# Optimization experiments

Hardware: AMD Instinct MI355X
Metric: run time of the kernel (lower is better)

Reference implementation:

```python
"""Hybrid decoder block (DEPTH layers) with parallel, gated token mixers.

Each layer: pre-RMSNorm -> ONE combined input projection whose columns are split among
  (A) native sparse attention (NSA): shared queries, separate K/V for compressed-block,
      selected-block (top-k, gathered) and sliding-window (banded) branches, per-head sigmoid
      branch gates, partial rotary (first quarter of each head dim, theta = 500000);
  (B) multi-scale causal pooling mixer (PoolFormer style): 4 channel groups, trailing means over
      2/4/8/16 positions minus the token, per-group linear map, per-channel scale;
  plus per-channel merge-gate logits for both branches.
Each branch is projected to D_MODEL, merged by sigmoid gates, one output projection, residual add;
then pre-RMSNorm squared-ReLU MLP with residual add. One final RMSNorm.

Input  x: (BATCH, SEQ, D_MODEL) float32
Output  : (BATCH, SEQ, D_MODEL)
"""
import jax, jax.numpy as jnp
from jax import lax
import numpy as np

D_MODEL = 1024
BATCH = 8
SEQ = 4096
DEPTH = 1

N_HEADS = 8
HEAD_DIM = 64
N_KV = 2
GROUP = N_HEADS // N_KV
ROT_DIM = HEAD_DIM // 4
ROPE_THETA = 500000.0
CMP_BLOCK = 32
CMP_STRIDE = 16
CMP_HIDDEN = 4 * HEAD_DIM
SEL_BLOCK = 64
SEL_TOPK = 16
WINDOW = 512
Q_BLOCK = 128
N_NSA_BRANCHES = 3
ATTN_WIDTH = N_HEADS * HEAD_DIM
KV_WIDTH = N_KV * HEAD_DIM
POOL_WIDTH = 512
POOL_WINDOWS = (2, 4, 8, 16)
POOL_GROUP = POOL_WIDTH // len(POOL_WINDOWS)
D_FF = 4 * D_MODEL
IN_SIZES = (ATTN_WIDTH, 6 * KV_WIDTH, N_NSA_BRANCHES * N_HEADS, POOL_WIDTH, 2 * D_MODEL)
IN_WIDTH = sum(IN_SIZES)
EPS = 1e-6
NEG_INF = -1e30
FORCE_SCORE = 1e4


def rms_norm(x, g):
    xf = x.astype(jnp.float32)
    y = xf * lax.rsqrt(jnp.mean(xf * xf, axis=-1, keepdims=True) + EPS)
    return (y * g.astype(jnp.float32)).astype(x.dtype)


def rope(x, pos):
    inv = ROPE_THETA ** (-jnp.arange(0, ROT_DIM, 2, dtype=jnp.float32) / ROT_DIM)
    ang = pos.astype(jnp.float32)[:, None] * inv
    cos, sin = jnp.cos(ang), jnp.sin(ang)
    xr = x[..., :ROT_DIM].astype(jnp.float32)
    x1, x2 = xr[..., :ROT_DIM // 2], xr[..., ROT_DIM // 2:]
    rot = jnp.concatenate([x1 * cos - x2 * sin, x2 * cos + x1 * sin], axis=-1)
    return jnp.concatenate([rot.astype(x.dtype), x[..., ROT_DIM:]], axis=-1)


def masked_softmax(s, mask):
    s = jnp.where(mask, s.astype(jnp.float32), NEG_INF)
    e = jnp.exp(s - jnp.max(s, axis=-1, keepdims=True)) * mask
    return e / jnp.maximum(jnp.sum(e, axis=-1, keepdims=True), 1e-30)


def cmp_to_sel_matrix(S):
    n_cmp = (S - CMP_BLOCK) // CMP_STRIDE + 1
    n_sel = S // SEL_BLOCK
    cs = np.arange(n_cmp)[:, None] * CMP_STRIDE
    js = np.arange(n_sel)[None, :] * SEL_BLOCK
    ov = np.clip(np.minimum(cs + CMP_BLOCK, js + SEL_BLOCK) - np.maximum(cs, js), 0, None)
    return jnp.asarray((ov / CMP_STRIDE).astype(np.float32))


def compress_blocks(k, pe, w1, w2):
    B, G, S, dh = k.shape
    ratio = CMP_BLOCK // CMP_STRIDE
    chunks = k.reshape(B, G, S // CMP_STRIDE, CMP_STRIDE, dh)
    n_cmp = S // CMP_STRIDE - ratio + 1
    blocks = jnp.concatenate([chunks[:, :, j:j + n_cmp] for j in range(ratio)], axis=3)
    flat = (blocks + pe).reshape(B, G, n_cmp, CMP_BLOCK * dh)
    return jax.nn.gelu(flat @ w1) @ w2


def nsa_attention(q_flat, kv_flat, gate_logits, pe_k, pe_v, ck_w1, ck_w2, cv_w1, cv_w2):
    B, S, _ = q_flat.shape
    dt = q_flat.dtype
    scale = HEAD_DIM ** -0.5
    t = jnp.arange(S)
    q = rope(q_flat.reshape(B, S, N_KV, GROUP, HEAD_DIM).transpose(0, 2, 3, 1, 4), t)

    def kv_heads(a):
        return a.reshape(B, S, N_KV, HEAD_DIM).transpose(0, 2, 1, 3)

    kc, vc, ks, vs, kw, vw = [kv_heads(a) for a in jnp.split(kv_flat, 6, axis=-1)]
    ks = rope(ks, t)
    kw = rope(kw, t)

    n_cmp = (S - CMP_BLOCK) // CMP_STRIDE + 1
    pos_c = jnp.arange(n_cmp) * CMP_STRIDE + CMP_BLOCK - 1
    k_cmp = rope(compress_blocks(kc, pe_k, ck_w1, ck_w2), pos_c)
    v_cmp = compress_blocks(vc, pe_v, cv_w1, cv_w2)
    s = jnp.einsum('bgrsd,bgcd->bgrsc', q, k_cmp) * scale
    p_cmp = masked_softmax(s, pos_c[None, :] <= t[:, None])
    o_cmp = jnp.einsum('bgrsc,bgcd->bgrsd', p_cmp.astype(dt), v_cmp)

    n_sel = S // SEL_BLOCK
    top = min(SEL_TOPK, n_sel)
    imp = jnp.einsum('bgrsc,cj->bgsj', p_cmp, cmp_to_sel_matrix(S))
    blk = jnp.arange(n_sel)[None, :]
    cur = (t // SEL_BLOCK)[:, None]
    imp = jnp.where(blk > cur, -FORCE_SCORE, imp)
    imp = jnp.where((blk == 0) | (blk == cur) | (blk == cur - 1), FORCE_SCORE, imp)
    _, sel_idx = lax.top_k(imp, top)

    nq = S // Q_BLOCK
    q_blocks = q.reshape(B, N_KV, GROUP, nq, Q_BLOCK, HEAD_DIM).transpose(3, 0, 1, 2, 4, 5)
    idx_blocks = sel_idx.reshape(B, N_KV, nq, Q_BLOCK, top).transpose(2, 0, 1, 3, 4)
    ks_blk = ks.reshape(B, N_KV, n_sel, SEL_BLOCK, HEAD_DIM)
    vs_blk = vs.reshape(B, N_KV, n_sel, SEL_BLOCK, HEAD_DIM)
    pad = ((0, 0), (0, 0), (WINDOW, 0), (0, 0))
    kw_pad = jnp.pad(kw, pad)
    vw_pad = jnp.pad(vw, pad)
    bi = jnp.arange(B)[:, None, None, None]
    gi = jnp.arange(N_KV)[None, :, None, None]
    offs = jnp.arange(SEL_BLOCK)
    band = WINDOW + Q_BLOCK

    def step(args):
        i, qb, ib = args
        qpos = i * Q_BLOCK + jnp.arange(Q_BLOCK)
        k_sel = ks_blk[bi, gi, ib].reshape(B, N_KV, Q_BLOCK, top * SEL_BLOCK, HEAD_DIM)
        v_sel = vs_blk[bi, gi, ib].reshape(B, N_KV, Q_BLOCK, top * SEL_BLOCK, HEAD_DIM)
        kpos = (ib[..., None] * SEL_BLOCK + offs).reshape(B, N_KV, Q_BLOCK, top * SEL_BLOCK)
        s_sel = jnp.einsum('bgrqd,bgqkd->bgrqk', qb, k_sel) * scale
        p_sel = masked_softmax(s_sel, (kpos <= qpos[:, None])[:, :, None])
        o_sel = jnp.einsum('bgrqk,bgqkd->bgrqd', p_sel.astype(dt), v_sel)
        k_win = lax.dynamic_slice_in_dim(kw_pad, i * Q_BLOCK, band, axis=2)
        v_win = lax.dynamic_slice_in_dim(vw_pad, i * Q_BLOCK, band, axis=2)
        wpos = i * Q_BLOCK - WINDOW + jnp.arange(band)
        dist = qpos[:, None] - wpos[None, :]
        wmask = (dist >= 0) & (dist < WINDOW) & (wpos >= 0)[None, :]
        s_win = jnp.einsum('bgrqd,bgkd->bgrqk', qb, k_win) * scale
        p_win = masked_softmax(s_win, wmask)
        o_win = jnp.einsum('bgrqk,bgkd->bgrqd', p_win.astype(dt), v_win)
        return o_sel, o_win

    o_sel, o_win = lax.map(step, (jnp.arange(nq), q_blocks, idx_blocks))
    o_sel = o_sel.transpose(1, 2, 3, 0, 4, 5).reshape(B, N_KV, GROUP, S, HEAD_DIM)
    o_win = o_win.transpose(1, 2, 3, 0, 4, 5).reshape(B, N_KV, GROUP, S, HEAD_DIM)

    g = jax.nn.sigmoid(gate_logits).reshape(B, S, N_NSA_BRANCHES, N_KV, GROUP).transpose(2, 0, 3, 4, 1)[..., None]
    o = g[0] * o_cmp + g[1] * o_sel + g[2] * o_win
    return o.transpose(0, 3, 1, 2, 4).reshape(B, S, ATTN_WIDTH)


def pool_mixer(u, w_pool, pool_scale):
    B, S, _ = u.shape
    uf = u.astype(jnp.float32)
    csp = jnp.concatenate([jnp.zeros((B, 1, POOL_WIDTH), jnp.float32), jnp.cumsum(uf, axis=1)], axis=1)
    t = jnp.arange(S)
    outs = []
    for gidx, w in enumerate(POOL_WINDOWS):
        lo, hi = gidx * POOL_GROUP, (gidx + 1) * POOL_GROUP
        c = csp[..., lo:hi]
        lower = jnp.concatenate([jnp.zeros((B, w - 1, POOL_GROUP), jnp.float32), c[:, :S - w + 1]], axis=1)
        cnt = jnp.minimum(t + 1, w).astype(jnp.float32)[:, None]
        outs.append((c[:, 1:] - lower) / cnt - uf[..., lo:hi])
    pooled = jnp.stack(outs, axis=2).astype(u.dtype)
    mixed = jnp.einsum('bsgc,gcd->bsgd', pooled, w_pool).reshape(B, S, POOL_WIDTH)
    return mixed * pool_scale


def hybrid_layer(x, norm_mix, w_in, cmp_pe_k, cmp_pe_v, cmp_k_w1, cmp_k_w2, cmp_v_w1, cmp_v_w2,
                 w_branch_attn, pool_w, pool_scale, w_branch_pool, w_out, norm_mlp, w_ff1, w_ff2):
    h = rms_norm(x, norm_mix)
    proj = h @ w_in
    q_flat, kv_flat, g_attn, u_pool, g_merge = jnp.split(proj, np.cumsum(IN_SIZES)[:-1].tolist(), axis=-1)
    a = nsa_attention(q_flat, kv_flat, g_attn, cmp_pe_k, cmp_pe_v, cmp_k_w1, cmp_k_w2, cmp_v_w1, cmp_v_w2) @ w_branch_attn
    b = pool_mixer(u_pool, pool_w, pool_scale) @ w_branch_pool
    ga, gb = jnp.split(jax.nn.sigmoid(g_merge), 2, axis=-1)
    x = x + (ga * a + gb * b) @ w_out
    h = rms_norm(x, norm_mlp)
    return x + jnp.square(jax.nn.relu(h @ w_ff1)) @ w_ff2


def setup_inputs(seed: int = 0) -> dict:
    key = jax.random.key(seed)
    ks = jax.random.split(key, 20)
    f32 = jnp.float32

    def nrm(k, shape, fan_in):
        return jax.random.normal(k, shape, f32) * (fan_in ** -0.5)

    def gain(k, shape):
        return 1.0 + 0.05 * jax.random.normal(k, shape, f32)

    L = DEPTH
    return {
        "x": jax.random.normal(ks[0], (BATCH, SEQ, D_MODEL), f32),
        "norm_mix": gain(ks[1], (L, D_MODEL)),
        "w_in": nrm(ks[2], (L, D_MODEL, IN_WIDTH), D_MODEL),
        "cmp_pe_k": 0.02 * jax.random.normal(ks[3], (L, CMP_BLOCK, HEAD_DIM), f32),
        "cmp_pe_v": 0.02 * jax.random.normal(ks[4], (L, CMP_BLOCK, HEAD_DIM), f32),
        "cmp_k_w1": nrm(ks[5], (L, CMP_BLOCK * HEAD_DIM, CMP_HIDDEN), CMP_BLOCK * HEAD_DIM),
        "cmp_k_w2": nrm(ks[6], (L, CMP_HIDDEN, HEAD_DIM), CMP_HIDDEN),
        "cmp_v_w1": nrm(ks[7], (L, CMP_BLOCK * HEAD_DIM, CMP_HIDDEN), CMP_BLOCK * HEAD_DIM),
        "cmp_v_w2": nrm(ks[8], (L, CMP_HIDDEN, HEAD_DIM), CMP_HIDDEN),
        "w_branch_attn": nrm(ks[9], (L, ATTN_WIDTH, D_MODEL), ATTN_WIDTH),
        "pool_w": nrm(ks[10], (L, len(POOL_WINDOWS), POOL_GROUP, POOL_GROUP), POOL_GROUP),
        "pool_scale": 1.0 + 0.1 * jax.random.normal(ks[11], (L, POOL_WIDTH), f32),
        "w_branch_pool": nrm(ks[12], (L, POOL_WIDTH, D_MODEL), POOL_WIDTH),
        "w_out": nrm(ks[13], (L, D_MODEL, D_MODEL), D_MODEL),
        "norm_mlp": gain(ks[14], (L, D_MODEL)),
        "w_ff1": nrm(ks[15], (L, D_MODEL, D_FF), D_MODEL),
        "w_ff2": nrm(ks[16], (L, D_FF, D_MODEL), D_FF),
        "norm_final": gain(ks[17], (D_MODEL,)),
    }


def reference(x, norm_mix, w_in, cmp_pe_k, cmp_pe_v, cmp_k_w1, cmp_k_w2, cmp_v_w1, cmp_v_w2,
              w_branch_attn, pool_w, pool_scale, w_branch_pool, w_out, norm_mlp, w_ff1, w_ff2,
              norm_final):
    for l in range(DEPTH):
        x = hybrid_layer(x, norm_mix[l], w_in[l], cmp_pe_k[l], cmp_pe_v[l], cmp_k_w1[l], cmp_k_w2[l],
                         cmp_v_w1[l], cmp_v_w2[l], w_branch_attn[l], pool_w[l], pool_scale[l],
                         w_branch_pool[l], w_out[l], norm_mlp[l], w_ff1[l], w_ff2[l])
    return rms_norm(x, norm_final)
```

## Files before the change

### kernel.hip

```cpp
#include <hip/hip_runtime.h>
#include <hip/hip_cooperative_groups.h>
#include <stdint.h>
#include <stdio.h>
namespace cg = cooperative_groups;

#define DI __device__ __forceinline__
#define LAS __attribute__((address_space(3)))
typedef unsigned short u16;
typedef __attribute__((ext_vector_type(8))) short bf16x8;
typedef __attribute__((ext_vector_type(4))) short s16x4;
typedef __attribute__((ext_vector_type(16))) float f32x16;
typedef __attribute__((ext_vector_type(4))) float f32x4;
typedef __attribute__((ext_vector_type(4))) unsigned u32x4;
typedef __attribute__((ext_vector_type(2))) unsigned u32x2;
typedef __attribute__((ext_vector_type(2))) float f32x2;
typedef __attribute__((ext_vector_type(2))) __bf16 bf16x2_t;
typedef LAS const char* lds_cptr;

constexpr int T_TOK = 32768, SEQ = 4096, DM = 1024;
constexpr int NPROJ = 4096;
constexpr int NTHR = 512;
constexpr int LDS_BYTES = 135168;
constexpr float NEGF = -1e30f;
constexpr float QSCALE = 0.125f * 1.4426950408889634f;
#ifndef REP_MASK
#define REP_MASK 0
#endif
#ifndef ATTN_PRIO
#define ATTN_PRIO 0
#endif
#ifndef FUSE_FINAL
#define FUSE_FINAL 1
#endif
#ifndef PH_MASK
#define PH_MASK 0xffff
#endif

struct Params {
  const float *x, *norm_mix, *w_in, *pe_k, *pe_v, *ck_w1, *ck_w2, *cv_w1, *cv_w2, *w_ba, *pool_w, *pool_scale, *w_bp,
      *w_out, *norm_mlp, *w_ff1, *w_ff2, *norm_final;
  float* out;
  u16 *xb, *w_in_t, *wa_t, *wbe_t, *wo_t, *w1_t, *w2_t, *cw1_t, *cw2_t;
  float *rstd0, *cbias;
  float2* rope;
  u16 *qb, *kvb;
  float* gate;
  u16 *ub, *gm, *hid, *kcmp, *vcmp, *pooled, *ob, *mb, *act;
  float *ssq, *ssq2;
  unsigned* bar;
};

DI unsigned pack_bf2(float a, float b) {
  f32x2 v = {a, b};
  bf16x2_t r = __builtin_convertvector(v, bf16x2_t);
  return __builtin_bit_cast(unsigned, r);
}
DI float bf_lo(unsigned u) { return __uint_as_float(u << 16); }
DI float bf_hi(unsigned u) { return __uint_as_float(u & 0xffff0000u); }
DI float sigmoidf_(float v) { return __builtin_amdgcn_rcpf(1.f + __builtin_amdgcn_exp2f(-1.4426950408889634f * v)); }
DI float gelu_tanh(float x) {
  float u = 0.7978845608028654f * (x + 0.044715f * x * x * x);
  float th = 1.f - 2.f / (__expf(2.f * u) + 1.f);
  return 0.5f * x * (1.f + th);
}
DI f32x16 mfma32(bf16x8 a, bf16x8 b, f32x16 c) { return __builtin_amdgcn_mfma_f32_32x32x16_bf16(a, b, c, 0, 0, 0); }
DI int opaque_tid() { int t; asm volatile("v_mov_b32 %0, %1" : "=v"(t) : "v"((int)threadIdx.x)); return t; }
DI f32x16 zero16() { f32x16 z; for (int i = 0; i < 16; ++i) z[i] = 0.f; return z; }
DI s16x4 vtr(lds_cptr p) { return __builtin_amdgcn_ds_read_tr16_b64_v4i16((LAS s16x4*)p); }
DI u32x4 pack8(const f32x4& a, const f32x4& b) {
  u32x4 w = {pack_bf2(a[0], a[1]), pack_bf2(a[2], a[3]), pack_bf2(b[0], b[1]), pack_bf2(b[2], b[3])};
  return w;
}

constexpr int BM = 256, BK = 64, HALF = 128, HTB = HALF * BK * 2;
DI int lds_byte(int r, int c) { const int st = (r >> 4) * 2 + (c >> 5), rr = r & 15, cc = c & 31, ob = rr * 64 + cc * 2; return st * 1024 + (ob ^ (((ob >> 9) & 1) << 5)); }
DI void stage_rc(int b, int& R, int& C) { const int st = b / 1024, sb = b % 1024, swz = sb ^ (((sb >> 9) & 1) << 5); R = (st >> 1) * 16 + swz / 64; C = (st & 1) * 32 + (swz % 64) / 2; }
DI int perm32(int rho) { const int n = rho >> 4, i = rho & 15; return 8 * (i >> 2) + 4 * n + (i & 3); }

struct Unit { int pm, pn, k0; };
struct Gemm { const u16* A; const u16* Bt; int lda, ldb, K; size_t kstepA, kstepB; };

struct Sched {
  int mode, G, bid;
  DI bool next(int i, Unit& u) const {
    u.k0 = 0;
    if (mode == 2) {
      int t;
      if (G >= 256) { if (i > 0 || (bid & 1) || (bid >> 1) >= 128) return false; t = bid >> 1; }
      else { t = i * G + bid; if (t >= 128) return false; }
      u.pm = t >> 2; u.pn = u.pm >> 4; u.k0 = (t & 3) * 8; return true;
    }
    if (mode == 3) {
      int t;
      if (G >= 256) { t = bid >> 3; if (i > 0 || (bid & 7) != (t & 7) || t >= 32) return false; }
      else { t = i * G + bid; if (t >= 32) return false; }
      u.pm = t; u.pn = t >> 4; return true;
    }
    const int nN = mode == 0 ? 16 : 4;
    if (G == 256) {
      const int x = bid & 7, j = bid >> 3;
      if (mode == 0) { if (i >= 8) return false; u.pn = (x & 3) * 4 + (j & 3); u.pm = (x >> 2) * 64 + i * 8 + (j >> 2); return true; }
      if (i >= 2) return false; u.pn = j & 3; u.pm = x * 16 + i * 8 + (j >> 2); return true;
    }
    const int t = i * G + bid;
    if (t >= nN * 128) return false;
    u.pn = t % nN; u.pm = t / nN; return true;
  }
};

template <class Epi>
DI void gemm_phase(LAS unsigned char* lds, const Gemm g, const Sched& S, const Epi& E) {
  const int tid = opaque_tid(), wid = __builtin_amdgcn_readfirstlane(tid >> 6), lane = tid & 63, wr = wid >> 2, wc = wid & 3, fr = lane & 15, fq = lane >> 4;
  const int nt = g.K / BK;
  unsigned voffA[2], voffB[2];
#pragma unroll
  for (int i = 0; i < 2; ++i) {
    int R, C; stage_rc(tid * 16 + i * 8192, R, C);
    const int Rb = (R & ~31) + perm32(R & 31);
    voffA[i] = (unsigned)(R * g.lda + C) * 2u; voffB[i] = (unsigned)(Rb * g.ldb + C) * 2u;
  }
  const size_t kstep = g.kstepB, kstepA = g.kstepA;
  const size_t hstepA = (size_t)HALF * g.lda * 2, hstepB = (size_t)HALF * g.ldb * 2;
  const size_t tstepA = 2 * hstepA, tstepB = 2 * hstepB;
  const unsigned ldsw = (unsigned)wid * 1024u;
  const int aoff = lds_byte(wr * 64 + fr, fq * 8), boff = lds_byte(wc * 32 + fr, fq * 8);
#define PG8_SA(b, h) (((b) * 2 + (h)) * HTB)
#define PG8_SB(b, h) ((4 + (b) * 2 + (h)) * HTB)
#define PG8_STAGE(bufoff, gbase, voff) do { _Pragma("unroll") for (int _i = 0; _i < 2; ++_i) \
    __builtin_amdgcn_global_load_lds((const unsigned*)((const char*)(gbase) + (voff)[_i]), (LAS unsigned*)(lds + (bufoff) + ldsw + _i * 8192), 16, 0, 0); } while (0)
#define PG8_LDA(dst, b, h) do { _Pragma("unroll") for (int m = 0; m < 4; ++m) _Pragma("unroll") for (int k = 0; k < 2; ++k) dst[m][k] = *(const LAS bf16x8*)(lds + PG8_SA(b, h) + aoff + m * 2048 + k * 1024); } while (0)
#define PG8_LDB(dst, b, h) do { _Pragma("unroll") for (int n = 0; n < 2; ++n) _Pragma("unroll") for (int k = 0; k < 2; ++k) dst[n][k] = *(const LAS bf16x8*)(lds + PG8_SB(b, h) + boff + n * 2048 + k * 1024); } while (0)
#define PG8_MMA(ai, bj, At, Bt) do { __builtin_amdgcn_s_setprio(1); _Pragma("unroll") for (int m = 0; m < 4; ++m) _Pragma("unroll") for (int n = 0; n < 2; ++n) _Pragma("unroll") for (int k = 0; k < 2; ++k) \
    acc[ai][bj][m][n] = __builtin_amdgcn_mfma_f32_16x16x32_bf16(Bt[n][k], At[m][k], acc[ai][bj][m][n], 0, 0, 0); __builtin_amdgcn_s_setprio(0); } while (0)
#define PG8_WAIT_V(n) asm volatile("s_waitcnt vmcnt(" #n ")" ::: "memory")
#define PG8_WAIT_L(n) asm volatile("s_waitcnt lgkmcnt(" #n ")" ::: "memory")
#define PG8_BAR __builtin_amdgcn_s_barrier()
#define PG8_SCHED __builtin_amdgcn_sched_barrier(0)
  Unit cur, nxt; int ui = 0;
  if (!S.next(0, cur)) return;
  f32x4 acc[2][2][4][2];
#pragma unroll
  for (int a = 0; a < 2; ++a)
#pragma unroll
    for (int b = 0; b < 2; ++b)
#pragma unroll
      for (int m = 0; m < 4; ++m)
#pragma unroll
        for (int n = 0; n < 2; ++n) acc[a][b][m][n] = (f32x4){0.f, 0.f, 0.f, 0.f};
  bf16x8 At[4][2], B0[2][2], B1[2][2];
  const char* cA = (const char*)g.A + (size_t)cur.pm * tstepA + (size_t)cur.k0 * kstepA; const char* cB = (const char*)g.Bt + (size_t)cur.pn * tstepB + (size_t)cur.k0 * kstep;
  PG8_STAGE(PG8_SB(0, 0), cB, voffB); PG8_STAGE(PG8_SA(0, 0), cA, voffA); PG8_STAGE(PG8_SB(0, 1), cB + hstepB, voffB); PG8_STAGE(PG8_SA(0, 1), cA + hstepA, voffA);
  if (wr == 1) PG8_BAR;
  PG8_WAIT_V(4); PG8_BAR;
  PG8_STAGE(PG8_SB(1, 0), cB + kstep, voffB); PG8_STAGE(PG8_SA(1, 0), cA + kstepA, voffA); PG8_STAGE(PG8_SB(1, 1), cB + hstepB + kstep, voffB);
  PG8_WAIT_V(6); PG8_BAR;
  for (;;) {
    const bool has_next = S.next(ui + 1, nxt);
    const char* nA = has_next ? (const char*)g.A + (size_t)nxt.pm * tstepA + (size_t)nxt.k0 * kstepA : cA; const char* nB = has_next ? (const char*)g.Bt + (size_t)nxt.pn * tstepB + (size_t)nxt.k0 * kstep : cB;
    for (int t = 0; t < nt; t += 2) {
      const bool last = (t == nt - 2);
      const char* a1 = cA + (size_t)(t + 1) * kstepA;
      const char* a2 = last ? nA : cA + (size_t)(t + 2) * kstepA; const char* b2 = last ? nB : cB + (size_t)(t + 2) * kstep;
      const char* a3 = a2 + kstepA; const char* b3 = b2 + kstep;
      PG8_LDB(B0, 0, 0); PG8_SCHED; PG8_LDA(At, 0, 0); PG8_STAGE(PG8_SA(1, 1), a1 + hstepA, voffA);
      PG8_WAIT_L(8); PG8_BAR; PG8_WAIT_L(0); PG8_MMA(0, 0, At, B0); PG8_BAR; PG8_SCHED;
      PG8_LDB(B1, 0, 1); PG8_STAGE(PG8_SB(0, 0), b2, voffB);
      PG8_BAR; PG8_WAIT_L(0); PG8_MMA(0, 1, At, B1); PG8_BAR;
      PG8_LDA(At, 0, 1); PG8_STAGE(PG8_SA(0, 0), a2, voffA);
      PG8_BAR; PG8_WAIT_L(0); PG8_MMA(1, 0, At, B0); PG8_BAR; PG8_SCHED;
      PG8_STAGE(PG8_SB(0, 1), b2 + hstepB, voffB);
      PG8_WAIT_V(6); PG8_BAR; PG8_MMA(1, 1, At, B1); PG8_BAR;
// ... 283 lines not shown
    if (fq == 0 && fr == 0) (void)xb_add(c, 1u);
    { unsigned sp = 0; while (xb_ld(c) < 16u) { __builtin_amdgcn_s_sleep(1); if (++sp > (1u << 20)) break; } }
#pragma unroll
    EPI_ROWS {
      const int row = EPI_ROW(u);
      unsigned long long* sp = (unsigned long long*)(ssq2 + (size_t)row * 16 + fq * 4);
      const unsigned long long q0 = __hip_atomic_load(sp, __ATOMIC_RELAXED, __HIP_MEMORY_SCOPE_AGENT);
      const unsigned long long q1 = __hip_atomic_load(sp + 1, __ATOMIC_RELAXED, __HIP_MEMORY_SCOPE_AGENT);
      float ss = (__uint_as_float((unsigned)q0) + __uint_as_float((unsigned)(q0 >> 32))) + (__uint_as_float((unsigned)q1) + __uint_as_float((unsigned)(q1 >> 32)));
      ss += __shfl_xor(ss, 16);
      ss += __shfl_xor(ss, 32);
      const float rs = rsqrtf(ss * (1.f / DM) + 1e-6f);
#pragma unroll
      for (int bj = 0; bj < 2; ++bj) {
        const int col = u.pn * BM + EPI_COL(bj);
        const f32x4* gp = (const f32x4*)(gfin + col);
        f32x4* op = (f32x4*)(out + (size_t)row * 1024 + col);
        op[0] = acc[ai][bj][m][0] * rs * gp[0]; op[1] = acc[ai][bj][m][1] * rs * gp[1];
      }
    }
  }
};

struct EpiFF1 {
  const Params& p;
  DI void operator()(AccRef acc, const Unit& u, int wr, int wc, int fr, int fq) const {
    f32x4 part[8];
#pragma unroll
    EPI_ROWS part[ai * 4 + m] = *(const f32x4*)(p.ssq + (size_t)EPI_ROW(u) * 16 + fq * 4);
    float rs8[8];
#pragma unroll
    for (int r = 0; r < 8; ++r) {
      float ss = (part[r][0] + part[r][1]) + (part[r][2] + part[r][3]);
      ss += __shfl_xor(ss, 16);
      ss += __shfl_xor(ss, 32);
      rs8[r] = rsqrtf(ss * (1.f / DM) + 1e-6f);
    }
#pragma unroll
    EPI_ROWS {
      const int row = EPI_ROW(u);
      const float rs = rs8[ai * 4 + m];
#pragma unroll
      for (int bj = 0; bj < 2; ++bj) {
        f32x4 v0 = acc[ai][bj][m][0] * rs, v1 = acc[ai][bj][m][1] * rs;
#pragma unroll
        for (int j = 0; j < 4; ++j) { const float r0 = fmaxf(v0[j], 0.f), r1 = fmaxf(v1[j], 0.f); v0[j] = r0 * r0; v1[j] = r1 * r1; }
        const int col = u.pn * BM + EPI_COL(bj);
        *(u32x4*)(p.act + ((size_t)(col >> 6) * T_TOK + row) * 64 + (col & 63)) = pack8(v0, v1);
      }
    }
  }
};

DI void p0_rows(const Params& p, int item) {
  const int w = threadIdx.x >> 6, lane = threadIdx.x & 63;
  const int row0 = item * 32 + w * 4;
  float4 v[4][4];
#pragma unroll
  for (int r = 0; r < 4; ++r) {
    const float4* src = (const float4*)(p.x + (size_t)(row0 + r) * DM);
#pragma unroll
    for (int i = 0; i < 4; ++i) v[r][i] = src[lane + 64 * i];
  }
#pragma unroll
  for (int r = 0; r < 4; ++r) {
    float ss = 0.f;
#pragma unroll
    for (int i = 0; i < 4; ++i) ss += v[r][i].x * v[r][i].x + v[r][i].y * v[r][i].y + v[r][i].z * v[r][i].z + v[r][i].w * v[r][i].w;
#pragma unroll
    for (int o = 32; o; o >>= 1) ss += __shfl_xor(ss, o);
    if (lane == 0) p.rstd0[row0 + r] = rsqrtf(ss * (1.f / DM) + 1e-6f);
    u32x2* dst = (u32x2*)(p.xb + (size_t)(row0 + r) * DM);
#pragma unroll
    for (int i = 0; i < 4; ++i) {
      u32x2 o = {pack_bf2(v[r][i].x, v[r][i].y), pack_bf2(v[r][i].z, v[r][i].w)};
      dst[lane + 64 * i] = o;
    }
  }
}

constexpr int TJ_WIN = 1024, TJ_WA = 128, TJ_WO = 256, TJ_W1 = 1024, TJ_W2 = 1024, TJ_C1 = 128, TJ_C2 = 16;
constexpr int TJ_TOTAL = TJ_WIN + TJ_WA + TJ_WO + TJ_W1 + TJ_W2 + 2 * TJ_C1 + 2 * TJ_C2;

DI void p0_transpose(const Params& p, int item, char* smem) {
  const int half = threadIdx.x >> 8, tid = threadIdx.x & 255;
  int idx = item * 2 + half;
  const float* src; u16* dst; const float* scale = nullptr; int K, N, kind = 0;
  if (idx < TJ_WIN) { src = p.w_in; dst = p.w_in_t; scale = p.norm_mix; K = 1024; N = 3864; kind = 1; }
  else if ((idx -= TJ_WIN) < TJ_WA) { src = p.w_ba; dst = p.wa_t; K = 512; N = 1024; }
  else if ((idx -= TJ_WA) < TJ_WO) { src = p.w_out; dst = p.wo_t; K = 1024; N = 1024; }
  else if ((idx -= TJ_WO) < TJ_W1) { src = p.w_ff1; dst = p.w1_t; scale = p.norm_mlp; K = 1024; N = 4096; }
  else if ((idx -= TJ_W1) < TJ_W2) { src = p.w_ff2; dst = p.w2_t; K = 4096; N = 1024; kind = 2; }
  else if ((idx -= TJ_W2) < TJ_C1) { src = p.ck_w1; dst = p.cw1_t; K = 2048; N = 256; }
  else if ((idx -= TJ_C1) < TJ_C1) { src = p.cv_w1; dst = p.cw1_t + 256 * 2048; K = 2048; N = 256; }
  else if ((idx -= TJ_C1) < TJ_C2) { src = p.ck_w2; dst = p.cw2_t; K = 256; N = 64; }
  else { idx -= TJ_C2; src = p.cv_w2; dst = p.cw2_t + 256 * 256; K = 256; N = 64; }
  const int nk = K >> 6;
  const int k0 = (idx % nk) * 64, n0 = (idx / nk) * 64;
  float* tile = (float*)(smem + half * 16640);
  __syncthreads();
#pragma unroll
  for (int i = 0; i < 4; ++i) {
    const int kk = (tid >> 4) + 16 * i, nn = (tid & 15) * 4;
    const int nd = n0 + nn;
    int sc;
    if (kind == 1) sc = nd < 1280 ? nd : (nd < 3840 ? nd + 24 : (nd < 3864 ? nd - 2560 : -1));
    else sc = nd < N ? nd : -1;
    float4 v = make_float4(0.f, 0.f, 0.f, 0.f);
    if (sc >= 0) v = *(const float4*)(src + (size_t)(k0 + kk) * N + sc);
    if (scale) { float s = scale[k0 + kk]; v.x *= s; v.y *= s; v.z *= s; v.w *= s; }
    tile[kk * 65 + nn + 0] = v.x; tile[kk * 65 + nn + 1] = v.y; tile[kk * 65 + nn + 2] = v.z; tile[kk * 65 + nn + 3] = v.w;
  }
  __syncthreads();
  {
    const int n = tid >> 2, kq = (tid & 3) * 16;
    unsigned o[8];
#pragma unroll
    for (int j = 0; j < 8; ++j) o[j] = pack_bf2(tile[(kq + 2 * j) * 65 + n], tile[(kq + 2 * j + 1) * 65 + n]);
    u32x4* d = (kind == 2) ? (u32x4*)(dst + ((size_t)(k0 >> 6) * 1024 + (n0 + n)) * 64 + kq)
                           : (u32x4*)(dst + (size_t)(n0 + n) * K + k0 + kq);
    u32x4 o0 = {o[0], o[1], o[2], o[3]}, o1 = {o[4], o[5], o[6], o[7]};
    d[0] = o0; d[1] = o1;
  }
}

DI void p0_weff(const Params& p, int item, char* smem) {
  const int g = item >> 4, n0 = (item & 15) * 64, tid = threadIdx.x;
  float* pw = (float*)smem;
  float* ws = (float*)(smem + 66048);
  __syncthreads();
  for (int e = tid; e < 128 * 128; e += NTHR) { const int c = e >> 7, d = e & 127; pw[c * 129 + d] = p.pool_w[(size_t)g * 16384 + e] * p.pool_scale[g * 128 + d]; }
  for (int e = tid; e < 128 * 64; e += NTHR) { const int d = e >> 6, n = e & 63; ws[e] = p.w_bp[(size_t)(g * 128 + d) * 1024 + n0 + n]; }
  __syncthreads();
  const int c = tid & 127, nq = (tid >> 7) * 16;
  float a[16];
#pragma unroll
  for (int j = 0; j < 16; ++j) a[j] = 0.f;
  for (int d = 0; d < 128; ++d) {
    const float w = pw[c * 129 + d];
#pragma unroll
    for (int j = 0; j < 16; ++j) a[j] += w * ws[d * 64 + nq + j];
  }
#pragma unroll
  for (int j = 0; j < 16; ++j) p.wbe_t[(size_t)(n0 + nq + j) * 512 + g * 128 + c] = (u16)(pack_bf2(a[j], 0.f) & 0xffffu);
}

DI void p0_cbias(const Params& p, int idx, char* smem) {
  const int kv = idx >> 3, nc = idx & 7, tid = threadIdx.x, n = tid & 31, part = tid >> 5;
  const float* pe = kv ? p.pe_v : p.pe_k;
  const float* w1 = kv ? p.cv_w1 : p.ck_w1;
  float s = 0.f;
  for (int k = part * 128; k < part * 128 + 128; ++k) s += pe[k] * w1[(size_t)k * 256 + nc * 32 + n];
  float* red = (float*)smem;
  __syncthreads();
  red[part * 32 + n] = s;
  __syncthreads();
  if (tid < 32) {
    float t = 0.f;
#pragma unroll
    for (int j = 0; j < 16; ++j) t += red[j * 32 + tid];
    p.cbias[kv * 256 + nc * 32 + tid] = t;
  }
}

DI void p0_rope(const Params& p, int idx) {
  const int e = idx * NTHR + threadIdx.x;
  const int pos = e >> 3, i = e & 7;
  const float inv = powf(500000.0f, -(float)(2 * i) / 16.0f);
  const float ang = (float)pos * inv;
  float sn, cs;
  sincosf(ang, &sn, &cs);
  p.rope[e] = make_float2(cs, sn);
}

DI void p2a_pool_item(const Params& p, int item) {
  const int idx = item * NTHR + threadIdx.x;
  const int t = idx >> 6, ch = (idx & 63) * 8;
  const int grp = ch >> 7, wlen = 2 << grp, s = t & (SEQ - 1);
  const int cnt = min(s + 1, wlen);
// ... 605 lines not shown
#pragma unroll
  for (int i = 0; i < 4; ++i) {
    float4 v = o4[lane + 64 * i], g = g4[lane + 64 * i];
    v.x *= rs * g.x; v.y *= rs * g.y; v.z *= rs * g.z; v.w *= rs * g.w;
    o4[lane + 64 * i] = v;
  }
}


#define XB_TMO      128
#define XB_XCNT(j)  (256  + 64 * (j))
#define XB_XSUB(j)  (1280 + 64 * (j))
#define XB_XGEN(j)  (2304 + 64 * (j))
#define XB_TOP      3328
#define XB_TOPGEN   3392
#define XCD_BAR_WORDS 3456
#define XB_SPIN_CAP (1u << 18)
DI unsigned xb_xcc_id() { return (unsigned)__builtin_amdgcn_s_getreg((3 << 11) | 20) & 0xFu; }
#define XB_SPIN(cond, bar) do { unsigned _sp = 0; while (cond) { __builtin_amdgcn_s_sleep(1); \
    if ((++_sp & 255u) == 0u) { if (xb_ld(&(bar)[XB_TMO])) break; if (_sp > XB_SPIN_CAP) { atomicAdd(&(bar)[XB_TMO], 1u); break; } } } } while (0)
struct XcdBarrier { unsigned* bar; unsigned x; volatile LAS unsigned* st; };
DI XcdBarrier xcd_barrier_post(unsigned* bar, volatile LAS unsigned* st) {
  XcdBarrier b; b.bar = bar; b.x = xb_xcc_id(); b.st = st;
  if (threadIdx.x == 0) (void)xb_add(&bar[XB_XCNT(b.x)], 1u);
  return b;
}
DI void xcd_barrier_complete(unsigned* bar, unsigned x, unsigned& nloc, unsigned& nx) {
  const unsigned G = gridDim.x * gridDim.y * gridDim.z;
  unsigned sum, cnt, mine, sp = 0u;
  for (;;) {
    sum = 0u; cnt = 0u; mine = 0u;
#pragma unroll
    for (unsigned j = 0; j < 16; ++j) { const unsigned c = xb_ld(&bar[XB_XCNT(j)]); sum += c; cnt += (c > 0u) ? 1u : 0u; mine = (j == x) ? c : mine; }
    if (sum == G) break;
    __builtin_amdgcn_s_sleep(1);
    if ((++sp & 255u) == 0u) { if (xb_ld(&bar[XB_TMO])) break; if (sp > XB_SPIN_CAP) { atomicAdd(&bar[XB_TMO], 1u); break; } }
  }
  nloc = mine > 0u ? mine : 1u; nx = cnt > 0u ? cnt : 1u;
}
DI void xcd_barrier(const XcdBarrier& b) {
  asm volatile("s_waitcnt vmcnt(0)" ::: "memory");
  __syncthreads();
  if (threadIdx.x == 0) {
    unsigned* bar = b.bar;
    __builtin_amdgcn_s_waitcnt(0);
    unsigned nloc = b.st[0], nx = b.st[1];
    if (nloc == 0u) { xcd_barrier_complete(bar, b.x, nloc, nx); b.st[0] = nloc; b.st[1] = nx; }
    const unsigned old = xb_add(&bar[XB_XSUB(b.x)], 1u);
    const unsigned gen = old / nloc;
    if (old + 1u == (gen + 1u) * nloc) {
      __builtin_amdgcn_fence(__ATOMIC_RELEASE, "agent");
      asm volatile("s_waitcnt vmcnt(0)" ::: "memory");
      const unsigned og = xb_add(&bar[XB_TOP], 1u);
      const unsigned tg = og / nx;
      if (og + 1u == (tg + 1u) * nx) xb_add(&bar[XB_TOPGEN], 1u);
      else XB_SPIN(xb_ld(&bar[XB_TOPGEN]) == tg, bar);
      __builtin_amdgcn_fence(__ATOMIC_ACQUIRE, "agent");
      xb_add(&bar[XB_XGEN(b.x)], 1u);
      asm volatile("s_waitcnt vmcnt(0)" ::: "memory");
    } else {
      XB_SPIN(xb_ld(&bar[XB_XGEN(b.x)]) == gen, bar);
      __builtin_amdgcn_fence(__ATOMIC_ACQUIRE, "agent");
      asm volatile("s_waitcnt vmcnt(0)" ::: "memory");
    }
  }
  __syncthreads();
}

__global__ void __launch_bounds__(NTHR, 2) nsa_pool_block_fwd(Params p) {
  extern __shared__ __attribute__((aligned(16))) unsigned char shm[];
  char* smem = (char*)shm;
  LAS unsigned char* lds = (LAS unsigned char*)shm;
  cg::grid_group grid = cg::this_grid();
  const int G = gridDim.x;
  const int bid = blockIdx.x;
  const int L = (G % 8 == 0) ? (bid % 8) * (G / 8) + bid / 8 : bid;
  volatile LAS unsigned* xst = (volatile LAS unsigned*)(lds + 133120);
  if (threadIdx.x < 4) xst[threadIdx.x] = 0u;
  __syncthreads();
  const XcdBarrier xb = xcd_barrier_post(p.bar, xst);

  if (PH_MASK & 1)
  {
    constexpr int N0 = 1024, N1 = N0 + TJ_TOTAL / 2, N2 = N1 + 64, N3 = N2 + 16, N4 = N3 + 64;
    for (int rep = 0; rep < ((REP_MASK & 1) ? 2 : 1); ++rep)
    for (int it = N4 - 1 - bid; it >= 0; it -= G) {
      if (it < N0) p0_rows(p, it);
      else if (it < N1) p0_transpose(p, it - N0, smem);
      else if (it < N2) p0_weff(p, it - N1, smem);
      else if (it < N3) p0_cbias(p, it - N2, smem);
      else p0_rope(p, it - N3);
    }
  }
  if (p.bar == nullptr) grid.sync();
  xcd_barrier(xb);
  if (PH_MASK & 2) {
    Sched S{0, G, bid};
    EpiProj E{p};
    for (int rep = 0; rep < ((REP_MASK & 2) ? 2 : 1); ++rep)
    gemm_phase(lds, Gemm{p.xb, p.w_in_t, DM, DM, DM, 128, 128}, S, E);
  }
  xcd_barrier(xb);
  if (PH_MASK & 4) for (int rep = 0; rep < ((REP_MASK & 4) ? 2 : 1); ++rep)
  {
    Sched S{2, G, bid};
    EpiCmpHid E{(float*)p.mb};
    gemm_phase(lds, Gemm{p.kvb, p.cw1_t, 1024, 2048, 512, 128, 128}, S, E);
    for (int it = bid; it < 4096; it += G) p2a_pool_item(p, it);
  }
  xcd_barrier(xb);
  if (PH_MASK & 8) {
    Sched S{3, G, bid};
    EpiCmpOut E{p};
    for (int i = 0;; ++i) {
      Unit u;
      if (!S.next(i, u)) break;
      const float* h32 = (const float*)p.mb;
      const float* bias = p.cbias + u.pn * 256;
      for (int e0 = threadIdx.x; e0 < 8192; e0 += 4 * NTHR) {
        f32x4 pv[4][4][2];
#pragma unroll
        for (int q = 0; q < 4; ++q) {
          const int e = e0 + q * NTHR, c = e >> 5, n8 = (e & 31) * 8;
#pragma unroll
          for (int ks = 0; ks < 4; ++ks) {
            const f32x4* sp = (const f32x4*)(h32 + ((size_t)((ks * 32 + u.pm) * 256 + c)) * 256 + n8);
            pv[q][ks][0] = sp[0]; pv[q][ks][1] = sp[1];
          }
        }
#pragma unroll
        for (int q = 0; q < 4; ++q) {
          const int e = e0 + q * NTHR, c = e >> 5, n8 = (e & 31) * 8;
          f32x4 v0 = *(const f32x4*)(bias + n8), v1 = *(const f32x4*)(bias + n8 + 4);
#pragma unroll
          for (int ks = 0; ks < 4; ++ks) { v0 += pv[q][ks][0]; v1 += pv[q][ks][1]; }
#pragma unroll
          for (int j = 0; j < 4; ++j) { v0[j] = gelu_tanh(v0[j]); v1[j] = gelu_tanh(v1[j]); }
          *(u32x4*)(p.hid + ((size_t)u.pm * 256 + c) * 256 + n8) = pack8(v0, v1);
        }
      }
    }
    asm volatile("s_waitcnt vmcnt(0)" ::: "memory");
    __syncthreads();
    gemm_phase(lds, Gemm{p.hid, p.cw2_t, 256, 256, 256, 128, 128}, S, E);
  }
  xcd_barrier(xb);
  if (ATTN_PRIO) { if (threadIdx.x >= 256) __builtin_amdgcn_s_setprio(2); }
  if (PH_MASK & 16) for (int rep = 0; rep < ((REP_MASK & 16) ? 2 : 1); ++rep)
  if (G == 256) {
    const int x = bid & 7, j = bid >> 3;
    for (int rd = 0; rd < 4; ++rd) {
      const int idx = rd * 32 + ((rd & 1) ? (31 - j) : j);
      attn_item(p, 2 * x + (idx & 1), 63 - (idx >> 1), smem);
    }
  } else
  for (int rd = 0; rd * G < 1024; ++rd) {
    const int i = rd * G + ((rd & 1) ? (G - 1 - L) : L);
    if (i < 1024) attn_item(p, i & 15, 63 - (i >> 4), smem);
  }
  xcd_barrier(xb);
  if (ATTN_PRIO) __builtin_amdgcn_s_setprio(0);
  if (PH_MASK & 32) {
    Sched S{1, G, bid};
    EpiMerge<0> E0{p};
    EpiMerge<1> E1{p};
    for (int rep = 0; rep < ((REP_MASK & 32) ? 2 : 1); ++rep) {
    gemm_phase(lds, Gemm{p.ob, p.wa_t, 512, 512, 512, 128, 128}, S, E0);
    gemm_phase(lds, Gemm{p.pooled, p.wbe_t, 512, 512, 512, 128, 128}, S, E1);
    }
  }
  xcd_barrier(xb);
  if (PH_MASK & 64) {
    Sched S{1, G, bid};
    EpiResid<true> E{p.x, p.out, p.xb, p.ssq};
    for (int rep = 0; rep < ((REP_MASK & 64) ? 2 : 1); ++rep)
    gemm_phase(lds, Gemm{p.mb, p.wo_t, DM, DM, DM, 128, 128}, S, E);
  }
  xcd_barrier(xb);
  if (PH_MASK & 128) {
    Sched S{0, G, bid};
    EpiFF1 E{p};
    for (int rep = 0; rep < ((REP_MASK & 128) ? 2 : 1); ++rep)
    gemm_phase(lds, Gemm{p.xb, p.w1_t, DM, DM, DM, 128, 128}, S, E);
  }
  xcd_barrier(xb);
#if FUSE_FINAL
  if (PH_MASK & 256) {
    Sched S{1, G, bid};
    EpiFinal E{p.out, p.norm_final, p.ssq2, p.bar + XCD_BAR_WORDS};
    gemm_phase(lds, Gemm{p.act, p.w2_t, 64, 64, 4096, (size_t)T_TOK * 128, (size_t)1024 * 128}, S, E);
  }
#else
  if (PH_MASK & 256) {
    Sched S{1, G, bid};
    EpiResid<false> E{p.out, p.out, nullptr, p.ssq2};
    gemm_phase(lds, Gemm{p.act, p.w2_t, 64, 64, 4096, (size_t)T_TOK * 128, (size_t)1024 * 128}, S, E);
  }
  xcd_barrier(xb);
  for (int it = bid; it < 4096; it += G) p10_rows(p, it);
#endif
}

extern "C" void kernel_launch(void* const* d_in, const int* in_sizes, int n_in, void* d_out, int out_size, void* d_ws,
                              size_t ws_size, hipStream_t stream) {
  (void)in_sizes; (void)n_in; (void)out_size; (void)ws_size;
  static int grid_blocks = 0;
  if (!grid_blocks) {
    int dev = 0, cus = 0, per_cu = 0;
    (void)hipGetDevice(&dev);
    (void)hipDeviceGetAttribute(&cus, hipDeviceAttributeMultiprocessorCount, dev);
    (void)hipFuncSetAttribute((const void*)nsa_pool_block_fwd, hipFuncAttributeMaxDynamicSharedMemorySize, LDS_BYTES);
    (void)hipOccupancyMaxActiveBlocksPerMultiprocessor(&per_cu, nsa_pool_block_fwd, NTHR, LDS_BYTES);
    if (per_cu > 1) per_cu = 1;
    if (per_cu < 1) per_cu = 1;
    grid_blocks = cus * per_cu;
  }
  Params p{};
  const float* const* in = (const float* const*)d_in;
  p.x = in[0]; p.norm_mix = in[1]; p.w_in = in[2]; p.pe_k = in[3]; p.pe_v = in[4]; p.ck_w1 = in[5]; p.ck_w2 = in[6];
  p.cv_w1 = in[7]; p.cv_w2 = in[8]; p.w_ba = in[9]; p.pool_w = in[10]; p.pool_scale = in[11]; p.w_bp = in[12];
  p.w_out = in[13]; p.norm_mlp = in[14]; p.w_ff1 = in[15]; p.w_ff2 = in[16]; p.norm_final = in[17];
  p.out = (float*)d_out;
  char* ws = (char*)d_ws;
  size_t off = 0;
  auto take = [&](size_t bytes) { char* r = ws + off; off += (bytes + 255) & ~(size_t)255; return r; };
  const size_t T = T_TOK;
  p.xb = (u16*)take(T * 1024 * 2);
// ... 33 lines not shown
```

Measured before the change: 1.590 ms.

## Defer late-weight transposes into idle blocks of the compression phase

Weight transposes are reordered so only the ones needed early (input projection, compression MLP weights) run in phase 0. The remaining transposes (branch, output, FF1, FF2 weights) move into the compression-MLP phase, where they run on blocks that have no work unit. The mode-2 schedule also changes which half of the blocks get units, so idle blocks are spread across XCDs. The aim is to shorten phase 0 by filling idle time in a later phase. The risk is extra load imbalance in that phase, and the idle-block rank formula has to be correct.

```diff
diff --git a/kernel.hip b/kernel.hip
--- a/kernel.hip
+++ b/kernel.hip
@@ -86,7 +86,7 @@
     u.k0 = 0;
     if (mode == 2) {
       int t;
-      if (G >= 256) { if (i > 0 || (bid & 1) || (bid >> 1) >= 128) return false; t = bid >> 1; }
+      if (G >= 256) { if (i > 0 || (bid & 1) != ((bid >> 3) & 1) || (bid >> 1) >= 128) return false; t = bid >> 1; }
       else { t = i * G + bid; if (t >= 128) return false; }
       u.pm = t >> 2; u.pn = u.pm >> 4; u.k0 = (t & 3) * 8; return true;
     }
@@ -536,19 +536,20 @@
 constexpr int TJ_WIN = 1024, TJ_WA = 128, TJ_WO = 256, TJ_W1 = 1024, TJ_W2 = 1024, TJ_C1 = 128, TJ_C2 = 16;
 constexpr int TJ_TOTAL = TJ_WIN + TJ_WA + TJ_WO + TJ_W1 + TJ_W2 + 2 * TJ_C1 + 2 * TJ_C2;
 
-DI void p0_transpose(const Params& p, int item, char* smem) {
+constexpr int TJ_EARLY = TJ_WIN + 2 * TJ_C1 + 2 * TJ_C2;
+DI void p0_transpose(const Params& p, int item, char* smem, int base) {
   const int half = threadIdx.x >> 8, tid = threadIdx.x & 255;
-  int idx = item * 2 + half;
+  int idx = item * 2 + half + base;
   const float* src; u16* dst; const float* scale = nullptr; int K, N, kind = 0;
   if (idx < TJ_WIN) { src = p.w_in; dst = p.w_in_t; scale = p.norm_mix; K = 1024; N = 3864; kind = 1; }
-  else if ((idx -= TJ_WIN) < TJ_WA) { src = p.w_ba; dst = p.wa_t; K = 512; N = 1024; }
+  else if ((idx -= TJ_WIN) < TJ_C1) { src = p.ck_w1; dst = p.cw1_t; K = 2048; N = 256; }
+  else if ((idx -= TJ_C1) < TJ_C1) { src = p.cv_w1; dst = p.cw1_t + 256 * 2048; K = 2048; N = 256; }
+  else if ((idx -= TJ_C1) < TJ_C2) { src = p.ck_w2; dst = p.cw2_t; K = 256; N = 64; }
+  else if ((idx -= TJ_C2) < TJ_C2) { src = p.cv_w2; dst = p.cw2_t + 256 * 256; K = 256; N = 64; }
+  else if ((idx -= TJ_C2) < TJ_WA) { src = p.w_ba; dst = p.wa_t; K = 512; N = 1024; }
   else if ((idx -= TJ_WA) < TJ_WO) { src = p.w_out; dst = p.wo_t; K = 1024; N = 1024; }
   else if ((idx -= TJ_WO) < TJ_W1) { src = p.w_ff1; dst = p.w1_t; scale = p.norm_mlp; K = 1024; N = 4096; }
-  else if ((idx -= TJ_W1) < TJ_W2) { src = p.w_ff2; dst = p.w2_t; K = 4096; N = 1024; kind = 2; }
-  else if ((idx -= TJ_W2) < TJ_C1) { src = p.ck_w1; dst = p.cw1_t; K = 2048; N = 256; }
-  else if ((idx -= TJ_C1) < TJ_C1) { src = p.cv_w1; dst = p.cw1_t + 256 * 2048; K = 2048; N = 256; }
-  else if ((idx -= TJ_C1) < TJ_C2) { src = p.ck_w2; dst = p.cw2_t; K = 256; N = 64; }
-  else { idx -= TJ_C2; src = p.cv_w2; dst = p.cw2_t + 256 * 256; K = 256; N = 64; }
+  else { idx -= TJ_W1; src = p.w_ff2; dst = p.w2_t; K = 4096; N = 1024; kind = 2; }
   const int nk = K >> 6;
   const int k0 = (idx % nk) * 64, n0 = (idx / nk) * 64;
   float* tile = (float*)(smem + half * 16640);
@@ -1320,11 +1321,11 @@
 
   if (PH_MASK & 1)
   {
-    constexpr int N0 = 1024, N1 = N0 + TJ_TOTAL / 2, N2 = N1 + 64, N3 = N2 + 16, N4 = N3 + 64;
+    constexpr int N0 = 1024, N1 = N0 + TJ_EARLY / 2, N2 = N1 + 64, N3 = N2 + 16, N4 = N3 + 64;
     for (int rep = 0; rep < ((REP_MASK & 1) ? 2 : 1); ++rep)
     for (int it = N4 - 1 - bid; it >= 0; it -= G) {
       if (it < N0) p0_rows(p, it);
-      else if (it < N1) p0_transpose(p, it - N0, smem);
+      else if (it < N1) p0_transpose(p, it - N0, smem, 0);
       else if (it < N2) p0_weff(p, it - N1, smem);
       else if (it < N3) p0_cbias(p, it - N2, smem);
       else p0_rope(p, it - N3);
@@ -1381,6 +1382,17 @@
     asm volatile("s_waitcnt vmcnt(0)" ::: "memory");
     __syncthreads();
     gemm_phase(lds, Gemm{p.hid, p.cw2_t, 256, 256, 256, 128, 128}, S, E);
+    { Unit u0; const bool has_unit = S.next(0, u0);
+      if (G >= 256) {
+        if (!has_unit) {
+          const int rank = bid - (bid >> 3) - (((bid & 7) > ((bid >> 3) & 7)) ? 1 : 0);
+          for (int it = rank; it < (TJ_TOTAL - TJ_EARLY) / 2; it += G - 32) p0_transpose(p, it, smem, TJ_EARLY);
+        }
+      } else {
+        __syncthreads();
+        for (int it = bid; it < (TJ_TOTAL - TJ_EARLY) / 2; it += G) p0_transpose(p, it, smem, TJ_EARLY);
+      }
+    }
   }
   xcd_barrier(xb);
   if (ATTN_PRIO) { if (threadIdx.x >= 256) __builtin_amdgcn_s_setprio(2); }
```

Measured after the change: 1.562 ms. No clear change (-1.7%).
